# Performance work log

Hardware: AMD Instinct MI355X
Metric: run time of the kernel (lower is better)

## Reference

```python
"""Hybrid bidirectional encoder block with parallel head groups (Hymba-style).

Per layer l (DEPTH layers, weights stacked on a leading DEPTH axis):
  x = x + 1/2 * SwiGLU_1(RMSNorm(x))                        (macaron half-step FFN)
  u = RMSNorm(x) @ W_in        columns: [c_q | c_kv | k_rope | hyena v, x1, x2]
  a = MLA(c_q, c_kv, k_rope)   (B, S, 8*64)  bidirectional multi-head latent attention
  h = Hyena-2(v, x1, x2)       (B, S, 512)   bidirectional implicit long convolutions
  x = x + (per-head RMSNorm(concat(a, h)) * g) @ W_out      (16 head groups of 64)
  x = x + 1/2 * SwiGLU_2(RMSNorm(x))                        (macaron half-step FFN)
Output: RMSNorm(x).
Inputs: x (BATCH, SEQ, D_MODEL) float32 plus per-layer weights. Output (BATCH, SEQ, D_MODEL).
"""
import math
import jax, jax.numpy as jnp
from jax import lax

D_MODEL = 1024
BATCH = 8
SEQ = 4096
DEPTH = 1

MIX_WIDTH = D_MODEL
HEAD_GROUP_DIM = 64
MLA_HEADS = 8
MLA_NOPE_DIM = 64
MLA_ROPE_DIM = 32
MLA_V_DIM = HEAD_GROUP_DIM
MLA_Q_RANK = 256
MLA_KV_RANK = 128
ROPE_THETA = 10000.0
Q_BLOCK = 128
HYENA_CHANNELS = MIX_WIDTH - MLA_HEADS * MLA_V_DIM
HYENA_GROUPS = HYENA_CHANNELS // HEAD_GROUP_DIM
HYENA_ORDER = 2
SHORT_CONV = 3
FILTER_BANDS = 16
FILTER_EMB = 2 * FILTER_BANDS + 1
FILTER_HIDDEN = 64
DECAY_TARGET = 1e-2
FAST_DECAY_PCT = 0.3
SLOW_DECAY_PCT = 1.5
MAX_DECAY = math.log(DECAY_TARGET) / FAST_DECAY_PCT
MIN_DECAY = math.log(DECAY_TARGET) / SLOW_DECAY_PCT
N_GROUPS = MLA_HEADS + HYENA_GROUPS
IN_COLS = MLA_Q_RANK + MLA_KV_RANK + MLA_ROPE_DIM + (HYENA_ORDER + 1) * HYENA_CHANNELS
IN_SPLITS = (MLA_Q_RANK, MLA_Q_RANK + MLA_KV_RANK, MLA_Q_RANK + MLA_KV_RANK + MLA_ROPE_DIM)
FFN_HIDDEN = 2816
FFN_RES = 0.5
EPS = 1e-6


def rmsnorm(x, g):
    xf = x.astype(jnp.float32)
    y = xf * lax.rsqrt(jnp.mean(xf * xf, axis=-1, keepdims=True) + EPS)
    return y.astype(x.dtype) * g


def swiglu(x, w_gate, w_up, w_down):
    return (jax.nn.silu(x @ w_gate) * (x @ w_up)) @ w_down


def rope_tables(seq):
    inv = 1.0 / (ROPE_THETA ** (jnp.arange(0, MLA_ROPE_DIM, 2, dtype=jnp.float32) / MLA_ROPE_DIM))
    ang = jnp.arange(seq, dtype=jnp.float32)[:, None] * inv[None, :]
    return jnp.cos(ang), jnp.sin(ang)


def apply_rope(x, cos, sin):
    half = x.shape[-1] // 2
    x1, x2 = x[..., :half], x[..., half:]
    cos = cos.astype(x.dtype)
    sin = sin.astype(x.dtype)
    return jnp.concatenate([x1 * cos - x2 * sin, x1 * sin + x2 * cos], axis=-1)


def mla(c_q, c_kv, k_rope, q_norm_g, w_uq, kv_norm_g, w_ukv):
    """Bidirectional MLA. c_q (B,S,Q_RANK), c_kv (B,S,KV_RANK), k_rope (B,S,ROPE)."""
    B, S, _ = c_q.shape
    q = (rmsnorm(c_q, q_norm_g) @ w_uq).reshape(B, S, MLA_HEADS, MLA_NOPE_DIM + MLA_ROPE_DIM)
    kv = (rmsnorm(c_kv, kv_norm_g) @ w_ukv).reshape(B, S, MLA_HEADS, MLA_NOPE_DIM + MLA_V_DIM)
    q_nope, q_pe = q[..., :MLA_NOPE_DIM], q[..., MLA_NOPE_DIM:]
    k_nope, v = kv[..., :MLA_NOPE_DIM], kv[..., MLA_NOPE_DIM:]
    cos, sin = rope_tables(S)
    q_pe = apply_rope(q_pe, cos[:, None, :], sin[:, None, :])
    k_pe = apply_rope(k_rope, cos, sin)
    scale = (MLA_NOPE_DIM + MLA_ROPE_DIM) ** -0.5
    q = jnp.concatenate([q_nope, q_pe], axis=-1) * scale
    k = jnp.concatenate([k_nope, jnp.broadcast_to(k_pe[:, :, None, :], (B, S, MLA_HEADS, MLA_ROPE_DIM))], axis=-1)
    n_blk = S // Q_BLOCK
    q_blocks = q.reshape(B, n_blk, Q_BLOCK, MLA_HEADS, q.shape[-1]).transpose(1, 0, 2, 3, 4)

    def attend(qb):
        s = jnp.einsum('bqhd,bkhd->bhqk', qb, k).astype(jnp.float32)
        p = jax.nn.softmax(s, axis=-1).astype(v.dtype)
        return jnp.einsum('bhqk,bkhd->bqhd', p, v)

    out = lax.map(attend, q_blocks)
    return out.transpose(1, 0, 2, 3, 4).reshape(B, S, MLA_HEADS * MLA_V_DIM)


def short_conv(u, w, b):
    """Centred depthwise conv of width SHORT_CONV. u (B,S,C), w (SHORT_CONV,C)."""
    S = u.shape[1]
    pad = SHORT_CONV // 2
    up = jnp.pad(u, ((0, 0), (pad, SHORT_CONV - 1 - pad), (0, 0)))
    y = b
    for tap in range(SHORT_CONV):
        y = y + up[:, tap:tap + S] * w[tap]
    return y


def hyena_filters(L, w1, b1, w2, b2, w3, freq):
    """Implicit bidirectional filters; returns rfft of length-2L kernels, (L+1, ORDER, C)."""
    f32 = jnp.float32
    pos = jnp.arange(L, dtype=f32)
    t = pos / max(L - 1, 1)
    bands = jnp.linspace(1e-4, FILTER_BANDS - 1, FILTER_BANDS, dtype=f32)
    ang = (2.0 * math.pi * pos / L)[:, None] * bands[None, :]
    z = jnp.concatenate([t[:, None], jnp.cos(ang), -jnp.sin(ang)], axis=-1)
    fr = freq.astype(f32)
    h = jnp.sin(fr * (z @ w1.astype(f32) + b1.astype(f32)))
    h = jnp.sin(fr * (h @ w2.astype(f32) + b2.astype(f32)))
    h = h @ w3.astype(f32)
    deltas = jnp.abs(jnp.linspace(MIN_DECAY, MAX_DECAY, HYENA_CHANNELS, dtype=f32))
    decay = jnp.exp(-t[:, None] * deltas[None, :])
    h = h.reshape(L, HYENA_ORDER, 2, HYENA_CHANNELS) * decay[:, None, None, :]
    h_fwd, h_bwd = h[:, :, 0], h[:, :, 1]
    k = jnp.concatenate([h_fwd, jnp.zeros((1, HYENA_ORDER, HYENA_CHANNELS), f32), h_bwd[:0:-1]], axis=0)
    k = k / jnp.sum(jnp.abs(k), axis=0, keepdims=True)
    return jnp.fft.rfft(k, axis=0)


def fftconv(u, k_f, d):
    """Bidirectional linear convolution via zero-padded FFT plus skip. u (B,L,C)."""
    L = u.shape[1]
    uf32 = u.astype(jnp.float32)
    u_f = jnp.fft.rfft(uf32, n=2 * L, axis=1)
    y = jnp.fft.irfft(u_f * k_f[None], n=2 * L, axis=1)[:, :L]
    return (y + uf32 * d.astype(jnp.float32)).astype(u.dtype)


def hyena(u, conv_w, conv_b, w1, b1, w2, b2, w3, freq, d_skip):
    """Order-2 Hyena: z1 = v, z2 = x1 * (h1 * z1), y = x2 * (h2 * z2)."""
    L = u.shape[1]
    u = short_conv(u, conv_w, conv_b)
    v, x1, x2 = jnp.split(u, HYENA_ORDER + 1, axis=-1)
    k_f = hyena_filters(L, w1, b1, w2, b2, w3, freq)
    z = fftconv(v, k_f[:, 0], d_skip[0]) * x1
    z = fftconv(z, k_f[:, 1], d_skip[1]) * x2
    return z


def setup_inputs(seed: int = 0) -> dict:
    key = jax.random.key(seed)
    ks = iter(jax.random.split(key, 40))

    def nrm(shape, scale):
        return jax.random.normal(next(ks), shape, jnp.float32) * scale

    def gain(shape):
        return 1.0 + nrm(shape, 0.02)

    L_ = DEPTH
    return {
        'x': nrm((BATCH, SEQ, D_MODEL), 1.0),
        'ffn1_norm_g': gain((L_, D_MODEL)),
        'ffn1_w_gate': nrm((L_, D_MODEL, FFN_HIDDEN), D_MODEL ** -0.5),
        'ffn1_w_up': nrm((L_, D_MODEL, FFN_HIDDEN), D_MODEL ** -0.5),
        'ffn1_w_down': nrm((L_, FFN_HIDDEN, D_MODEL), FFN_HIDDEN ** -0.5),
        'mix_norm_g': gain((L_, D_MODEL)),
        'w_in': nrm((L_, D_MODEL, IN_COLS), D_MODEL ** -0.5),
        'q_norm_g': gain((L_, MLA_Q_RANK)),
        'w_uq': nrm((L_, MLA_Q_RANK, MLA_HEADS * (MLA_NOPE_DIM + MLA_ROPE_DIM)), MLA_Q_RANK ** -0.5),
        'kv_norm_g': gain((L_, MLA_KV_RANK)),
        'w_ukv': nrm((L_, MLA_KV_RANK, MLA_HEADS * (MLA_NOPE_DIM + MLA_V_DIM)), MLA_KV_RANK ** -0.5),
        'hyena_conv_w': nrm((L_, SHORT_CONV, (HYENA_ORDER + 1) * HYENA_CHANNELS), SHORT_CONV ** -0.5),
        'hyena_conv_b': nrm((L_, (HYENA_ORDER + 1) * HYENA_CHANNELS), 0.01),
        'filt_w1': nrm((L_, FILTER_EMB, FILTER_HIDDEN), FILTER_EMB ** -0.5),
        'filt_b1': nrm((L_, FILTER_HIDDEN), 0.01),
        'filt_w2': nrm((L_, FILTER_HIDDEN, FILTER_HIDDEN), FILTER_HIDDEN ** -0.5),
        'filt_b2': nrm((L_, FILTER_HIDDEN), 0.01),
        'filt_w3': nrm((L_, FILTER_HIDDEN, HYENA_ORDER * 2 * HYENA_CHANNELS), FILTER_HIDDEN ** -0.5),
        'filt_freq': gain((L_, FILTER_HIDDEN)),
        'hyena_d': nrm((L_, HYENA_ORDER, HYENA_CHANNELS), 0.1),
        'head_norm_g': gain((L_, MIX_WIDTH)),
        'w_out': nrm((L_, MIX_WIDTH, D_MODEL), MIX_WIDTH ** -0.5),
        'ffn2_norm_g': gain((L_, D_MODEL)),
        'ffn2_w_gate': nrm((L_, D_MODEL, FFN_HIDDEN), D_MODEL ** -0.5),
        'ffn2_w_up': nrm((L_, D_MODEL, FFN_HIDDEN), D_MODEL ** -0.5),
        'ffn2_w_down': nrm((L_, FFN_HIDDEN, D_MODEL), FFN_HIDDEN ** -0.5),
        'final_norm_g': gain((D_MODEL,)),
    }


def reference(x, ffn1_norm_g, ffn1_w_gate, ffn1_w_up, ffn1_w_down, mix_norm_g, w_in,
              q_norm_g, w_uq, kv_norm_g, w_ukv, hyena_conv_w, hyena_conv_b,
              filt_w1, filt_b1, filt_w2, filt_b2, filt_w3, filt_freq, hyena_d,
              head_norm_g, w_out, ffn2_norm_g, ffn2_w_gate, ffn2_w_up, ffn2_w_down,
              final_norm_g):
    B, S, _ = x.shape
    for l in range(DEPTH):
        x = x + FFN_RES * swiglu(rmsnorm(x, ffn1_norm_g[l]), ffn1_w_gate[l], ffn1_w_up[l], ffn1_w_down[l])
        u = rmsnorm(x, mix_norm_g[l]) @ w_in[l]
        c_q, c_kv, k_rope, u_hy = jnp.split(u, IN_SPLITS, axis=-1)
        a = mla(c_q, c_kv, k_rope, q_norm_g[l], w_uq[l], kv_norm_g[l], w_ukv[l])
        h = hyena(u_hy, hyena_conv_w[l], hyena_conv_b[l], filt_w1[l], filt_b1[l],
                  filt_w2[l], filt_b2[l], filt_w3[l], filt_freq[l], hyena_d[l])
        mix = jnp.concatenate([a, h], axis=-1).reshape(B, S, N_GROUPS, HEAD_GROUP_DIM)
        mix = rmsnorm(mix, head_norm_g[l].reshape(N_GROUPS, HEAD_GROUP_DIM)).reshape(B, S, MIX_WIDTH)
        x = x + mix @ w_out[l]
        x = x + FFN_RES * swiglu(rmsnorm(x, ffn2_norm_g[l]), ffn2_w_gate[l], ffn2_w_up[l], ffn2_w_down[l])
    return rmsnorm(x, final_norm_g)
```

## Files before the change

### kernel.hip

```cpp
#include <hip/hip_runtime.h>
#include <hip/hip_cooperative_groups.h>
#include <cstdio>
namespace cg = cooperative_groups;
namespace pg8 {
#define PG8_LAS __attribute__((address_space(3)))
typedef unsigned short bf16_t;
typedef short bf16x8 __attribute__((ext_vector_type(8)));
typedef float f32x4 __attribute__((ext_vector_type(4)));
typedef unsigned u32x4 __attribute__((ext_vector_type(4)));
constexpr int BM = 256, BK = 64, HALF = 128, HTB = HALF * BK * 2  , STAGE_BYTES = 8 * HTB, NXCD = 8, WGM = 8;

__host__ __device__ __forceinline__ int lds_byte(int r, int c) { const int st = (r >> 4) * 2 + (c >> 5), rr = r & 15, cc = c & 31, ob = rr * 64 + cc * 2; return st * 1024 + (ob ^ (((ob >> 9) & 1) << 5)); }
__host__ __device__ __forceinline__ void stage_rc(int b, int& R, int& C) { const int st = b / 1024, sb = b % 1024, swz = sb ^ (((sb >> 9) & 1) << 5); R = (st >> 1) * 16 + swz / 64; C = (st & 1) * 32 + (swz % 64) / 2; }
__host__ __device__ __forceinline__ int perm32(int rho) { const int n = rho >> 4, i = rho & 15; return 8 * (i >> 2) + 4 * n + (i & 3); }

struct Unit { int pm, pn; };
struct Gemm { const bf16_t* A; const bf16_t* Bt; int M, N, K; };

struct StaticOrder {
    int nM, nN, nwg, G, c;
    __host__ __device__ void init(int M, int N, int G_, int c_) { nM = M / BM; nN = N / BM; nwg = nM * nN; G = G_; c = c_; }
    __host__ __device__ bool next(int i, Unit& u) const {
        const long L = (long)i * G + c; if (L >= nwg) return false;
        int wgid = (int)L; { const int q = nwg / NXCD, r = nwg % NXCD, xcd = wgid % NXCD, off = wgid / NXCD; wgid = (xcd < r ? xcd * (q + 1) : r * (q + 1) + (xcd - r) * q) + off; }
        const int nig = WGM * nN, gid = wgid / nig, fm = gid * WGM, gsz = (nM - fm) < WGM ? (nM - fm) : WGM;
        u.pm = fm + ((wgid % nig) % gsz); u.pn = (wgid % nig) / gsz; return true;
    }
    __device__ __forceinline__ void a_ready(const Unit&) const {}
    __device__ __forceinline__ void done(const Unit&) const {}
};
typedef unsigned u32x2 __attribute__((ext_vector_type(2)));
typedef __bf16 bf16x2_t __attribute__((ext_vector_type(2)));
typedef float f32x2_t __attribute__((ext_vector_type(2)));
__device__ __forceinline__ unsigned pk2(float lo, float hi) { f32x2_t v = {lo, hi}; bf16x2_t b = __builtin_convertvector(v, bf16x2_t); return __builtin_bit_cast(unsigned, b); }
__device__ __forceinline__ float silu_mul(float g, float u) { return g * __builtin_amdgcn_rcpf(1.0f + __expf(-g)) * u; }
struct EpiSwiGLU {
    static constexpr bool PERM = true, AFTER_DRAIN = false;
    bf16_t* H; int ldh;
    __device__ __forceinline__ void operator()(const f32x4 (&acc)[2][2][4][2], const Unit& u, int wr, int wc, int fr, int fq) const {
        const int row0 = u.pm * BM + wr * 64 + fr, col0 = u.pn * HALF + wc * 32 + 8 * fq;
#pragma unroll
        for (int ai = 0; ai < 2; ++ai)
#pragma unroll
            for (int m = 0; m < 4; ++m) { bf16_t* rowp = H + (size_t)(row0 + ai * HALF + m * 16) * ldh + col0;
                const f32x4 g0 = acc[ai][0][m][0], g1 = acc[ai][0][m][1], u0 = acc[ai][1][m][0], u1 = acc[ai][1][m][1];
                u32x4 w; w.x = pk2(silu_mul(g0[0], u0[0]), silu_mul(g0[1], u0[1])); w.y = pk2(silu_mul(g0[2], u0[2]), silu_mul(g0[3], u0[3]));
                w.z = pk2(silu_mul(g1[0], u1[0]), silu_mul(g1[1], u1[1])); w.w = pk2(silu_mul(g1[2], u1[2]), silu_mul(g1[3], u1[3]));
                *(u32x4*)rowp = w; }
    }
};
struct EpiResid {
    static constexpr bool PERM = false, AFTER_DRAIN = false;
    const float* base; float* out; int ldc; float alpha;
    __device__ __forceinline__ void operator()(const f32x4 (&acc)[2][2][4][2], const Unit& u, int wr, int wc, int fr, int fq) const {
        const int row0 = u.pm * BM + wr * 64 + fr, col0 = u.pn * BM + wc * 32 + 4 * fq;
#pragma unroll
        for (int ai = 0; ai < 2; ++ai)
#pragma unroll
            for (int m = 0; m < 4; ++m) { const size_t off = (size_t)(row0 + ai * HALF + m * 16) * ldc + col0;
#pragma unroll
                for (int bj = 0; bj < 2; ++bj)
#pragma unroll
                    for (int n = 0; n < 2; ++n) { const size_t o = off + bj * HALF + n * 16; const f32x4 b = *(const f32x4*)(base + o); *(f32x4*)(out + o) = b + alpha * acc[ai][bj][m][n]; }
                asm volatile("" ::: "memory"); }
    }
};
struct EpiUA {
    static constexpr bool PERM = false, AFTER_DRAIN = true;
    bf16_t* CQN; bf16_t* CKVN; bf16_t* KPE; const float* qg; const float* kvg; const f32x2_t* tab;
    __device__ __forceinline__ void fused(f32x4 (&acc)[2][2][4][2], const Unit& u, int wr, int wc, int fr, int fq, PG8_LAS unsigned char* lds, int wid, int lane) const {
        PG8_LAS float* P = (PG8_LAS float*)lds;
        const bool isq = (u.pn == 0);
#pragma unroll
        for (int ai = 0; ai < 2; ++ai)
#pragma unroll
            for (int m = 0; m < 4; ++m) { float sq = 0.f;
#pragma unroll
                for (int bj = 0; bj < 2; ++bj) if (isq || bj == 0)
#pragma unroll
                    for (int n = 0; n < 2; ++n) { const f32x4 v = acc[ai][bj][m][n]; sq += (v[0] * v[0] + v[1] * v[1]) + (v[2] * v[2] + v[3] * v[3]); }
                sq += __shfl_xor(sq, 16); sq += __shfl_xor(sq, 32);
                if (fq == 0) P[(ai * HALF + wr * 64 + m * 16 + fr) * 4 + wc] = sq; }
        __syncthreads();
        const float invn = isq ? (1.0f / 256.0f) : (1.0f / 128.0f);
        const int row0 = u.pm * BM + wr * 64 + fr;
#pragma unroll
        for (int ai = 0; ai < 2; ++ai)
#pragma unroll
            for (int m = 0; m < 4; ++m) { const int lr = ai * HALF + wr * 64 + m * 16 + fr, row = u.pm * BM + lr;
                const f32x4 pp = *(const PG8_LAS f32x4*)(P + lr * 4);
                const float rstd = 1.0f / sqrtf(((pp[0] + pp[1]) + (pp[2] + pp[3])) * invn + 1e-6f);
#pragma unroll
                for (int bj = 0; bj < 2; ++bj)
#pragma unroll
                    for (int n = 0; n < 2; ++n) { const int col = bj * HALF + wc * 32 + n * 16 + 4 * fq; const f32x4 v = acc[ai][bj][m][n];
                        u32x2 w = (u32x2){0u, 0u};
                        if (isq) { const f32x4 g = *(const f32x4*)(qg + col); w.x = pk2(v[0] * rstd * g[0], v[1] * rstd * g[1]); w.y = pk2(v[2] * rstd * g[2], v[3] * rstd * g[3]); *(u32x2*)(CQN + (size_t)row * 256 + col) = w; }
                        else { if (bj == 0) { const f32x4 g = *(const f32x4*)(kvg + col); w.x = pk2(v[0] * rstd * g[0], v[1] * rstd * g[1]); w.y = pk2(v[2] * rstd * g[2], v[3] * rstd * g[3]); }
                               *(u32x2*)(CKVN + (size_t)row * 256 + col) = w; } }
                if (!isq && wc == 0) { const int pos = row & 4095; const f32x4 x1 = acc[ai][1][m][0], x2 = acc[ai][1][m][1]; float y1[4], y2[4];
#pragma unroll
                    for (int e = 0; e < 4; ++e) { const f32x2_t cs = tab[pos * 16 + 4 * fq + e]; y1[e] = x1[e] * cs.x - x2[e] * cs.y; y2[e] = x1[e] * cs.y + x2[e] * cs.x; }
                    u32x2 a; a.x = pk2(y1[0], y1[1]); a.y = pk2(y1[2], y1[3]); u32x2 b; b.x = pk2(y2[0], y2[1]); b.y = pk2(y2[2], y2[3]);
                    *(u32x2*)(KPE + (size_t)row * 32 + 4 * fq) = a; *(u32x2*)(KPE + (size_t)row * 32 + 16 + 4 * fq) = b; }
                asm volatile("" ::: "memory"); }
        __syncthreads();
    }
};
struct EpiF32 {
    static constexpr bool PERM = false, AFTER_DRAIN = false;
    float* C; int ldc;
    __device__ __forceinline__ void operator()(const f32x4 (&acc)[2][2][4][2], const Unit& u, int wr, int wc, int fr, int fq) const {
        const int row0 = u.pm * BM + wr * 64 + fr, col0 = u.pn * BM + wc * 32 + 4 * fq;
#pragma unroll
        for (int ai = 0; ai < 2; ++ai)
#pragma unroll
            for (int m = 0; m < 4; ++m) { float* rowp = C + (size_t)(row0 + ai * HALF + m * 16) * ldc + col0;
#pragma unroll
                for (int bj = 0; bj < 2; ++bj)
#pragma unroll
                    for (int n = 0; n < 2; ++n) *(f32x4*)(rowp + bj * HALF + n * 16) = acc[ai][bj][m][n]; }
    }
};
struct EpiBf16P {
    static constexpr bool PERM = true, AFTER_DRAIN = false;
    bf16_t* O; size_t ldc;
    __device__ __forceinline__ void operator()(const f32x4 (&acc)[2][2][4][2], const Unit& u, int wr, int wc, int fr, int fq) const {
        const int row0 = u.pm * BM + wr * 64 + fr, col0 = u.pn * BM + wc * 32 + 8 * fq;
#pragma unroll
        for (int ai = 0; ai < 2; ++ai)
#pragma unroll
            for (int m = 0; m < 4; ++m) { bf16_t* rowp = O + (size_t)(row0 + ai * HALF + m * 16) * ldc + col0;
#pragma unroll
                for (int bj = 0; bj < 2; ++bj) { const f32x4 v0 = acc[ai][bj][m][0], v1 = acc[ai][bj][m][1];
                    u32x4 w; w.x = pk2(v0[0], v0[1]); w.y = pk2(v0[2], v0[3]); w.z = pk2(v1[0], v1[1]); w.w = pk2(v1[2], v1[3]);
                    *(u32x4*)(rowp + bj * HALF) = w; } }
    }
};
struct EpiQ {
    static constexpr bool PERM = false, AFTER_DRAIN = false;
    bf16_t* Q; const f32x2_t* tab; float scale;
    __device__ __forceinline__ void operator()(const f32x4 (&acc)[2][2][4][2], const Unit& u, int wr, int wc, int fr, int fq) const {
        const int row0 = u.pm * BM + wr * 64 + fr, colb = u.pn * BM + wc * 32;
#pragma unroll
        for (int ai = 0; ai < 2; ++ai)
#pragma unroll
            for (int m = 0; m < 4; ++m) { const int row = row0 + ai * HALF + m * 16, pos = row & 4095;
#pragma unroll
                for (int bj = 0; bj < 2; ++bj) { const int cgp = colb + bj * HALF; const bool pe = ((cgp >> 5) % 3) == 2;
                    f32x4 a = acc[ai][bj][m][0], b = acc[ai][bj][m][1];
                    if (pe) {
#pragma unroll
                        for (int e = 0; e < 4; ++e) { const f32x2_t cs = tab[pos * 16 + 4 * fq + e]; const float x1 = a[e], x2 = b[e]; a[e] = x1 * cs.x - x2 * cs.y; b[e] = x1 * cs.y + x2 * cs.x; } }
                    a = a * scale; b = b * scale;
                    bf16_t* qp = Q + (size_t)row * 768 + cgp + 4 * fq;
                    u32x2 w0; w0.x = pk2(a[0], a[1]); w0.y = pk2(a[2], a[3]); *(u32x2*)qp = w0;
                    u32x2 w1; w1.x = pk2(b[0], b[1]); w1.y = pk2(b[2], b[3]); *(u32x2*)(qp + 16) = w1;
                    asm volatile("" ::: "memory"); } }
    }
};
template <class Epi, class Sched>
__device__ __forceinline__ void gemm_phase(PG8_LAS unsigned char* lds, const Gemm g, const Sched& S, const Epi& E) {
    const int tid = threadIdx.x, wid = __builtin_amdgcn_readfirstlane(tid >> 6), lane = tid & 63, wr = wid >> 2, wc = wid & 3, fr = lane & 15, fq = lane >> 4;
    const int K = g.K, nt = K / BK;
    unsigned voffA[2], voffB[2];
#pragma unroll
    for (int i = 0; i < 2; ++i) { int R, C; stage_rc(tid * 16 + i * 8192, R, C); const int Rb = Epi::PERM ? ((R & ~31) + perm32(R & 31)) : R;
        voffA[i] = (unsigned)(R * K + C) * 2u; voffB[i] = (unsigned)(Rb * K + C) * 2u; }
    const size_t kstep = (size_t)(BK * 2);
    const size_t hstep = (size_t)HALF * K * 2;
    const size_t tstep = 2 * hstep;
    const unsigned ldsw = (unsigned)wid * 1024u;
    const int aoff = lds_byte(wr * 64 + fr, fq * 8), boff = lds_byte(wc * 32 + fr, fq * 8);
#define PG8_SA(b, h) (((b) * 2 + (h)) * HTB)
#define PG8_SB(b, h) ((4 + (b) * 2 + (h)) * HTB)
#define PG8_STAGE(bufoff, gbase, voff) do { _Pragma("unroll") for (int _i = 0; _i < 2; ++_i) \
        __builtin_amdgcn_global_load_lds((const unsigned*)((const char*)(gbase) + (voff)[_i]), (PG8_LAS unsigned*)(lds + (bufoff) + ldsw + _i * 8192), 16, 0, 0); } while (0)
#define PG8_LDA(dst, b, h) do { _Pragma("unroll") for (int m = 0; m < 4; ++m) _Pragma("unroll") for (int k = 0; k < 2; ++k) dst[m][k] = *(const PG8_LAS bf16x8*)(lds + PG8_SA(b, h) + aoff + m * 2048 + k * 1024); } while (0)
#define PG8_LDB(dst, b, h) do { _Pragma("unroll") for (int n = 0; n < 2; ++n) _Pragma("unroll") for (int k = 0; k < 2; ++k) dst[n][k] = *(const PG8_LAS bf16x8*)(lds + PG8_SB(b, h) + boff + n * 2048 + k * 1024); } while (0)
#define PG8_MMA(ai, bj, At, Bt) do { __builtin_amdgcn_s_setprio(1); _Pragma("unroll") for (int m = 0; m < 4; ++m) _Pragma("unroll") for (int n = 0; n < 2; ++n) _Pragma("unroll") for (int k = 0; k < 2; ++k) \
        acc[ai][bj][m][n] = __builtin_amdgcn_mfma_f32_16x16x32_bf16(Bt[n][k], At[m][k], acc[ai][bj][m][n], 0, 0, 0); __builtin_amdgcn_s_setprio(0); } while (0)
#define PG8_WAIT_V(n) asm volatile("s_waitcnt vmcnt(" #n ")" ::: "memory")
#define PG8_WAIT_L(n) asm volatile("s_waitcnt lgkmcnt(" #n ")" ::: "memory")
#define PG8_BAR __builtin_amdgcn_s_barrier()
#define PG8_SCHED __builtin_amdgcn_sched_barrier(0)
    Unit cur, nxt; int ui = 0;
    if (!S.next(0, cur)) return;
    f32x4 acc[2][2][4][2];
#pragma unroll
    for (int a = 0; a < 2; ++a)
#pragma unroll
        for (int b = 0; b < 2; ++b)
#pragma unroll
            for (int m = 0; m < 4; ++m)
#pragma unroll
                for (int n = 0; n < 2; ++n) acc[a][b][m][n] = (f32x4){0.f, 0.f, 0.f, 0.f};
    bf16x8 At[4][2], B0[2][2], B1[2][2];
    const char* cA = (const char*)g.A + (size_t)cur.pm * tstep; const char* cB = (const char*)g.Bt + (size_t)cur.pn * tstep;
    S.a_ready(cur);
    PG8_STAGE(PG8_SB(0, 0), cB, voffB); PG8_STAGE(PG8_SA(0, 0), cA, voffA); PG8_STAGE(PG8_SB(0, 1), cB + hstep, voffB); PG8_STAGE(PG8_SA(0, 1), cA + hstep, voffA);
    if (wr == 1) PG8_BAR;
    PG8_WAIT_V(4); PG8_BAR;
    PG8_STAGE(PG8_SB(1, 0), cB + kstep, voffB); PG8_STAGE(PG8_SA(1, 0), cA + kstep, voffA); PG8_STAGE(PG8_SB(1, 1), cB + hstep + kstep, voffB);
    PG8_WAIT_V(6); PG8_BAR;
    for (;;) {
        const bool has_next = S.next(ui + 1, nxt);
        const char* nA = has_next ? (const char*)g.A + (size_t)nxt.pm * tstep : cA; const char* nB = has_next ? (const char*)g.Bt + (size_t)nxt.pn * tstep : cB;
        for (int t = 0; t < nt; t += 2) {
            const bool last = (t == nt - 2);
            const char* a1 = cA + (size_t)(t + 1) * kstep;
            const char* a2 = last ? nA : cA + (size_t)(t + 2) * kstep; const char* b2 = last ? nB : cB + (size_t)(t + 2) * kstep;
            const char* a3 = a2 + kstep; const char* b3 = b2 + kstep;
            if (last && has_next) S.a_ready(nxt);
            PG8_LDB(B0, 0, 0); PG8_SCHED; PG8_LDA(At, 0, 0); PG8_STAGE(PG8_SA(1, 1), a1 + hstep, voffA);
            PG8_WAIT_L(8); PG8_BAR; PG8_WAIT_L(0); PG8_MMA(0, 0, At, B0); PG8_BAR; PG8_SCHED;
            PG8_LDB(B1, 0, 1); PG8_STAGE(PG8_SB(0, 0), b2, voffB);
            PG8_BAR; PG8_WAIT_L(0); PG8_MMA(0, 1, At, B1); PG8_BAR;
            PG8_LDA(At, 0, 1); PG8_STAGE(PG8_SA(0, 0), a2, voffA);
            PG8_BAR; PG8_WAIT_L(0); PG8_MMA(1, 0, At, B0); PG8_BAR; PG8_SCHED;
            PG8_STAGE(PG8_SB(0, 1), b2 + hstep, voffB);
            PG8_WAIT_V(6); PG8_BAR; PG8_MMA(1, 1, At, B1); PG8_BAR;
            PG8_LDB(B0, 1, 0); PG8_SCHED; PG8_LDA(At, 1, 0); PG8_STAGE(PG8_SA(0, 1), a2 + hstep, voffA);
            PG8_WAIT_L(8); PG8_BAR; PG8_WAIT_L(0); PG8_MMA(0, 0, At, B0); PG8_BAR; PG8_SCHED;
            PG8_LDB(B1, 1, 1); PG8_STAGE(PG8_SB(1, 0), b3, voffB);
            PG8_BAR; PG8_WAIT_L(0); PG8_MMA(0, 1, At, B1); PG8_BAR;
            PG8_LDA(At, 1, 1); PG8_STAGE(PG8_SA(1, 0), a3, voffA);
            PG8_BAR; PG8_WAIT_L(0); PG8_MMA(1, 0, At, B0); PG8_BAR; PG8_SCHED;
            PG8_STAGE(PG8_SB(1, 1), b3 + hstep, voffB);
            PG8_WAIT_V(6); PG8_BAR; PG8_MMA(1, 1, At, B1); PG8_BAR;
        }
        if constexpr (!Epi::AFTER_DRAIN) { E(acc, cur, wr, wc, fr, fq); S.done(cur); }
        if (!has_next) break;
#pragma unroll
        for (int a = 0; a < 2; ++a)
#pragma unroll
            for (int b = 0; b < 2; ++b)
#pragma unroll
                for (int m = 0; m < 4; ++m)
#pragma unroll
                    for (int n = 0; n < 2; ++n) acc[a][b][m][n] = (f32x4){0.f, 0.f, 0.f, 0.f};
        cur = nxt; cA = nA; cB = nB; ++ui;
    }
    PG8_WAIT_V(0);
    if (wr == 0) PG8_BAR;
    PG8_BAR;
    if constexpr (Epi::AFTER_DRAIN) { E.fused(acc, cur, wr, wc, fr, fq, lds, wid, lane); S.done(cur); }
#undef PG8_SA
#undef PG8_SB
#undef PG8_STAGE
#undef PG8_LDA
#undef PG8_LDB
#undef PG8_MMA
#undef PG8_WAIT_V
#undef PG8_WAIT_L
#undef PG8_BAR
#undef PG8_SCHED
}
}

#define LAS __attribute__((address_space(3)))
using pg8::bf16_t; using pg8::bf16x8; using pg8::f32x4; using pg8::u32x4; using pg8::u32x2; using pg8::f32x2_t; using pg8::pk2;
typedef float f32x16 __attribute__((ext_vector_type(16)));
constexpr int MTOK = 32768, DM = 1024, FFH = 2816, SEQ = 4096, NB = 8;
constexpr float EPSN = 1e-6f;
constexpr size_t MiB = 1u << 20;
constexpr size_t WS_CTL = 0, WS_BAR = 16384, CTL_ZERO = 32768;
constexpr size_t WS_W1GU = 2 * MiB, WS_W1D = 13 * MiB, WS_W2GU = 19 * MiB, WS_W2D = 30 * MiB;
constexpr size_t WS_WINA = 36 * MiB, WS_WINB = 37 * MiB, WS_WUQ = 40 * MiB, WS_WUK = 41 * MiB, WS_WUV = 41 * MiB + 512 * 1024, WS_WOUT = 42 * MiB;
constexpr size_t WS_ROPE = 44 * MiB, WS_FILT = 46 * MiB, WS_XN = 80 * MiB, WS_H = 144 * MiB;
constexpr size_t WS_UA = 144 * MiB, WS_UT = 208 * MiB, WS_KPE = 304 * MiB;
constexpr size_t WS_CQN = 320 * MiB, WS_CKVN = 336 * MiB, WS_Q = 352 * MiB  , WS_KN = 448 * MiB, WS_VT = 480 * MiB, WS_HYT = WS_UA  , WS_END = 512 * MiB;
constexpr size_t WS_MIXN = WS_XN;
constexpr int LDS_BYTES = 147456;
constexpr int NPHASE = 14;

__device__ __forceinline__ float wave_sum(float v) {
#pragma unroll
    for (int o = 1; o < 64; o <<= 1) v += __shfl_xor(v, o);
    return v;
}
__device__ __forceinline__ float bf2f(unsigned short b) { return __uint_as_float(((unsigned)b) << 16); }
__device__ __forceinline__ f32x16 mfma32(bf16x8 a, bf16x8 b, f32x16 c) { return __builtin_amdgcn_mfma_f32_32x32x16_bf16(a, b, c, 0, 0, 0); }
__device__ __forceinline__ void sincos_rr(float x, float& sn, float& cs) {
    const float n = rintf(x * 0.15915494309189535f);
    float r = fmaf(-n, 6.2831854820251465f, x); r = fmaf(-n, -1.7484555314695172e-7f, r);
    sn = __sinf(r); cs = __cosf(r);
}
#define LDS_WAIT() asm volatile("s_waitcnt lgkmcnt(0)" ::: "memory")

struct Params { const float* in[27]; float* out; unsigned char* ws; int ph_lo, ph_hi; };

__device__ __forceinline__ void tr_item(const float* src, int ldsrc, int scol0, int k0, bool valid, bf16_t* dst, int lddst, int drow0, LAS float* scr, int lane) {
    if (valid) {
#pragma unroll 8
        for (int i = 0; i < 32; ++i) { const int kk = 2 * i + (lane >> 5); scr[kk * 33 + (lane & 31)] = src[(size_t)(k0 + kk) * ldsrc + scol0 + (lane & 31)]; }
    } else {
#pragma unroll 8
        for (int i = 0; i < 32; ++i) { const int kk = 2 * i + (lane >> 5); scr[kk * 33 + (lane & 31)] = 0.f; }
    }
    LDS_WAIT();
    const int c = lane & 7;
#pragma unroll
    for (int j = 0; j < 4; ++j) { const int n = (lane >> 3) + 8 * j; const LAS float* s = scr + (8 * c) * 33 + n;
        u32x4 o; o.x = pk2(s[0 * 33], s[1 * 33]); o.y = pk2(s[2 * 33], s[3 * 33]); o.z = pk2(s[4 * 33], s[5 * 33]); o.w = pk2(s[6 * 33], s[7 * 33]);
        *(u32x4*)(dst + (size_t)(drow0 + n) * lddst + k0 + 8 * c) = o; }
    LDS_WAIT();
}

__device__ __forceinline__ void rms_rows2_bf16(const float* xa, const float* xb, const float* g, bf16_t* oa, bf16_t* ob, int lane) {
    const f32x4* ra = (const f32x4*)xa + lane; const f32x4* rb = (const f32x4*)xb + lane; const f32x4* gr = (const f32x4*)g + lane;
    f32x4 va[4], vb[4]; float sa = 0.f, sb = 0.f;
// ... 335 lines not shown
            if (og + 1u == (tg + 1u) * nx) xb_add(&bar[XB_TOPGEN], 1u);
            else XB_SPIN(xb_ld(&bar[XB_TOPGEN]) == tg, bar);
            __builtin_amdgcn_fence(__ATOMIC_ACQUIRE, "agent");
            xb_add(&bar[XB_XGEN(b.x)], 1u);
            asm volatile("s_waitcnt vmcnt(0)" ::: "memory");
        } else {
            XB_SPIN(xb_ld(&bar[XB_XGEN(b.x)]) == gen, bar);
            __builtin_amdgcn_fence(__ATOMIC_ACQUIRE, "agent");
            asm volatile("s_waitcnt vmcnt(0)" ::: "memory");
        }
    }
    __syncthreads();
}

__global__ void __launch_bounds__(512) fwd_megakernel(Params p) {
    extern __shared__ __attribute__((aligned(16))) unsigned char lds_raw[];
    LAS unsigned char* lds = (LAS unsigned char*)lds_raw;
    cg::grid_group grid = cg::this_grid();
    const int tid = threadIdx.x, lane = tid & 63, wave = __builtin_amdgcn_readfirstlane(tid >> 6);
    const int G = gridDim.x, bx = blockIdx.x;
    const int vcu = (G % 8 == 0) ? (bx % 8) * (G / 8) + bx / 8 : bx;
    const int gw = vcu * 8 + wave, NGW = G * 8;
    unsigned char* ws = p.ws;
    const int lo = p.ph_lo, hi = p.ph_hi;
    const bool fuse5 = (G == 256) && (lo <= 4 && 5 < hi);
    volatile LAS unsigned* bst = (volatile LAS unsigned*)(lds + LDS_BYTES - 64);
    if (tid < 2) bst[tid] = 0u;
    __syncthreads();
    const XcdBarrier xbar = xcd_barrier_post((unsigned*)(ws + WS_BAR), bst);
#ifndef P0SEL
#define P0SEL 15
#endif
#ifndef REPMASK
#define REPMASK 0
#endif
#define NREP(k) ((((REPMASK) >> (k)) & 1) ? 2 : 1)
#ifndef P6SEL
#define P6SEL 7
#endif
#ifndef PHMASK
#define PHMASK 0xffff
#endif
#define IN(k) (((PHMASK >> (k)) & 1) && lo <= (k) && (k) < hi)
#define SEAM(k) do { if (IN(k) && IN((k) + 1)) { if ((k) == 0) grid.sync(); else xcd_barrier(xbar); if ((REPMASK >> 15) & 1) xcd_barrier(xbar); } } while (0)
    bf16_t* XN = (bf16_t*)(ws + WS_XN); bf16_t* HB = (bf16_t*)(ws + WS_H);

    if (IN(0)) {
        LAS float* scr = (LAS float*)(lds + wave * 16384);
        constexpr int I_GU = 16 * 176, I_D = 44 * 32, I_INA = 16 * 16, I_INB = 16 * 48, I_UQ = 4 * 24, I_UK = 4 * 16, I_OUT = 16 * 32;
        constexpr int NITEMS = 2 * (I_GU + I_D) + I_INA + I_INB + I_UQ + 2 * I_UK + I_OUT;
        for (int rep = 0; rep < NREP(0); ++rep) if (P0SEL & 1) for (int it = gw; it < NITEMS; it += NGW) {
            int r = it;
            bool done = false;
#pragma unroll
            for (int f = 0; f < 2; ++f) {
                if (done) break;
                const float* wg = p.in[f ? 23 : 2]; const float* wu = p.in[f ? 24 : 3]; const float* wd = p.in[f ? 25 : 4];
                bf16_t* GU = (bf16_t*)(ws + (f ? WS_W2GU : WS_W1GU)); bf16_t* DD = (bf16_t*)(ws + (f ? WS_W2D : WS_W1D));
                if (r < I_GU) { const int kb = r / 176, nb = r - kb * 176, pn = nb >> 3, rb = nb & 7;
                    tr_item(rb < 4 ? wg : wu, FFH, 128 * pn + 32 * (rb & 3), 64 * kb, true, GU, DM, 32 * nb, scr, lane); done = true; break; }
                r -= I_GU;
                if (r < I_D) { const int kb = r / 32, nb = r - kb * 32; tr_item(wd, DM, 32 * nb, 64 * kb, true, DD, FFH, 32 * nb, scr, lane); done = true; break; }
                r -= I_D;
            }
            if (done) continue;
            if (r < I_INA) { const int kb = r / 16, nb = r - kb * 16; tr_item(p.in[6], 1952, 32 * nb, 64 * kb, nb < 13, (bf16_t*)(ws + WS_WINA), DM, 32 * nb, scr, lane); continue; } r -= I_INA;
            if (r < I_INB) { const int kb = r / 48, nb = r - kb * 48; tr_item(p.in[6], 1952, 416 + 32 * nb, 64 * kb, true, (bf16_t*)(ws + WS_WINB), DM, 32 * nb, scr, lane); continue; } r -= I_INB;
            if (r < I_UQ) { const int kb = r / 24, nb = r - kb * 24; tr_item(p.in[8], 768, 32 * nb, 64 * kb, true, (bf16_t*)(ws + WS_WUQ), 256, 32 * nb, scr, lane); continue; } r -= I_UQ;
            if (r < I_UK) { const int kb = r / 16, nb = r - kb * 16; tr_item(p.in[10], 1024, 128 * (nb >> 1) + 32 * (nb & 1), 64 * kb, kb < 2, (bf16_t*)(ws + WS_WUK), 256, 32 * nb, scr, lane); continue; } r -= I_UK;
            if (r < I_UK) { const int kb = r / 16, nb = r - kb * 16; tr_item(p.in[10], 1024, 128 * (nb >> 1) + 64 + 32 * (nb & 1), 64 * kb, kb < 2, (bf16_t*)(ws + WS_WUV), 256, 32 * nb, scr, lane); continue; } r -= I_UK;
            { const int kb = r / 32, nb = r - kb * 32; tr_item(p.in[21], DM, 32 * nb, 64 * kb, true, (bf16_t*)(ws + WS_WOUT), DM, 32 * nb, scr, lane); }
        }
        if (P0SEL & 2) { f32x2_t* tab = (f32x2_t*)(ws + WS_ROPE);
          for (int idx = gw * 64 + lane; idx < SEQ * 16; idx += NGW * 64) { const int s = idx >> 4, i = idx & 15;
              const float inv = exp2f(-(float)i * 0.8304820237218406f); const float ang = (float)s * inv; float sn, cs; sincos_rr(ang, sn, cs); tab[idx] = (f32x2_t){cs, sn}; } }
        __syncthreads();
        if (P0SEL & 4) for (int pb = bx; pb < 256; pb += G) filter_block(p, lds, pb, tid);
        for (int rep = 0; rep < NREP(13); ++rep) if (P0SEL & 8) for (int m = gw; m + NGW < MTOK; m += 2 * NGW) rms_rows2_bf16(p.in[0] + (size_t)m * DM, p.in[0] + (size_t)(m + NGW) * DM, p.in[1], XN + (size_t)m * DM, XN + (size_t)(m + NGW) * DM, lane);
    }
    SEAM(0);
    if (IN(1)) for (int rep = 0; rep < NREP(1); ++rep) { __syncthreads(); pg8::Gemm g{XN, (const bf16_t*)(ws + WS_W1GU), MTOK, 2 * FFH, DM}; pg8::StaticOrder S; S.init(MTOK, 2 * FFH, G, bx);
        pg8::EpiSwiGLU E{HB, FFH}; pg8::gemm_phase<pg8::EpiSwiGLU, pg8::StaticOrder>(lds, g, S, E); }
    SEAM(1);
    if (IN(2)) for (int rep = 0; rep < NREP(2); ++rep) { __syncthreads(); pg8::Gemm g{HB, (const bf16_t*)(ws + WS_W1D), MTOK, DM, FFH}; pg8::StaticOrder S; S.init(MTOK, DM, G, bx);
        pg8::EpiResid E{p.in[0], p.out, DM, 0.5f}; pg8::gemm_phase<pg8::EpiResid, pg8::StaticOrder>(lds, g, S, E); }
    SEAM(2);
    if (IN(3)) for (int rep = 0; rep < NREP(3); ++rep) { for (int m = gw; m + NGW < MTOK; m += 2 * NGW) rms_rows2_bf16(p.out + (size_t)m * DM, p.out + (size_t)(m + NGW) * DM, p.in[5], XN + (size_t)m * DM, XN + (size_t)(m + NGW) * DM, lane); }
    SEAM(3);
    if (IN(4)) for (int rep = 0; rep < NREP(4); ++rep) { __syncthreads();
        if (fuse5) { pg8::Gemm g{XN, (const bf16_t*)(ws + WS_WINA), MTOK, 512, DM}; pg8::StaticOrder S; S.init(MTOK, 512, G, bx);
          pg8::EpiUA E{(bf16_t*)(ws + WS_CQN), (bf16_t*)(ws + WS_CKVN), (bf16_t*)(ws + WS_KPE), p.in[7], p.in[9], (const f32x2_t*)(ws + WS_ROPE)};
          pg8::gemm_phase<pg8::EpiUA, pg8::StaticOrder>(lds, g, S, E); }
        else { pg8::Gemm g{XN, (const bf16_t*)(ws + WS_WINA), MTOK, 512, DM}; pg8::StaticOrder S; S.init(MTOK, 512, G, bx);
          pg8::EpiF32 E{(float*)(ws + WS_UA), 512}; pg8::gemm_phase<pg8::EpiF32, pg8::StaticOrder>(lds, g, S, E); }
        { pg8::Gemm g{(const bf16_t*)(ws + WS_WINB), XN, 1536, MTOK, DM}; pg8::StaticOrder S; S.init(1536, MTOK, G, bx);
          pg8::EpiBf16P E{(bf16_t*)(ws + WS_UT), (size_t)MTOK}; pg8::gemm_phase<pg8::EpiBf16P, pg8::StaticOrder>(lds, g, S, E); } }
    SEAM(4);
    if (IN(5) && !fuse5) for (int rep = 0; rep < NREP(5); ++rep) {
        const float* UA = (const float*)(ws + WS_UA); bf16_t* CQN = (bf16_t*)(ws + WS_CQN); bf16_t* CKVN = (bf16_t*)(ws + WS_CKVN); bf16_t* KPE = (bf16_t*)(ws + WS_KPE);
        const f32x2_t* tab = (const f32x2_t*)(ws + WS_ROPE);
        const f32x4 gq = ((const f32x4*)p.in[7])[lane]; const f32x4 gk = lane < 32 ? ((const f32x4*)p.in[9])[lane] : (f32x4){0.f, 0.f, 0.f, 0.f};
        for (int row = gw; row < MTOK; row += NGW) {
            const f32x4* ur = (const f32x4*)(UA + (size_t)row * 512);
            const f32x4 a = ur[lane], bq = ur[64 + lane];
            const float rq = 1.0f / sqrtf(wave_sum((a.x * a.x + a.y * a.y) + (a.z * a.z + a.w * a.w)) * (1.0f / 256.0f) + EPSN);
            u32x2 w; w.x = pk2(a.x * rq * gq.x, a.y * rq * gq.y); w.y = pk2(a.z * rq * gq.z, a.w * rq * gq.w);
            *((u32x2*)(CQN + (size_t)row * 256) + lane) = w;
            const float skv = lane < 32 ? (bq.x * bq.x + bq.y * bq.y) + (bq.z * bq.z + bq.w * bq.w) : 0.f;
            const float rkv = 1.0f / sqrtf(wave_sum(skv) * (1.0f / 128.0f) + EPSN);
            u32x2 wk = (u32x2){0u, 0u};
            if (lane < 32) { wk.x = pk2(bq.x * rkv * gk.x, bq.y * rkv * gk.y); wk.y = pk2(bq.z * rkv * gk.z, bq.w * rkv * gk.w); }
            *((u32x2*)(CKVN + (size_t)row * 256) + lane) = wk;
            f32x4 pr; pr.x = __shfl_xor(bq.x, 4); pr.y = __shfl_xor(bq.y, 4); pr.z = __shfl_xor(bq.z, 4); pr.w = __shfl_xor(bq.w, 4);
            if (lane >= 32 && lane < 40) { const int pos = row & 4095; const bool first = lane < 36; const int i0 = 4 * ((lane - 32) & 3);
                float ov[4];
#pragma unroll
                for (int e = 0; e < 4; ++e) { const f32x2_t cs = tab[pos * 16 + i0 + e]; const float x1 = first ? bq[e] : pr[e], x2 = first ? pr[e] : bq[e]; ov[e] = first ? x1 * cs.x - x2 * cs.y : x1 * cs.y + x2 * cs.x; }
                u32x2 wo; wo.x = pk2(ov[0], ov[1]); wo.y = pk2(ov[2], ov[3]);
                *(u32x2*)(KPE + (size_t)row * 32 + 4 * (lane - 32)) = wo; }
        }
    }
    if (!fuse5) SEAM(5);
    if (IN(6)) for (int rep = 0; rep < NREP(6); ++rep) { __syncthreads();
        if (P6SEL & 1) { pg8::Gemm g{(const bf16_t*)(ws + WS_CQN), (const bf16_t*)(ws + WS_WUQ), MTOK, 768, 256}; pg8::StaticOrder S; S.init(MTOK, 768, G, bx);
          pg8::EpiF32 E{(float*)(ws + WS_Q), 768}; pg8::gemm_phase<pg8::EpiF32, pg8::StaticOrder>(lds, g, S, E); }
        if (P6SEL & 2) { pg8::Gemm g{(const bf16_t*)(ws + WS_CKVN), (const bf16_t*)(ws + WS_WUK), MTOK, 512, 256}; pg8::StaticOrder S; S.init(MTOK, 512, G, bx);
          pg8::EpiBf16P E{(bf16_t*)(ws + WS_KN), (size_t)512}; pg8::gemm_phase<pg8::EpiBf16P, pg8::StaticOrder>(lds, g, S, E); }
        if (P6SEL & 4) { pg8::Gemm g{(const bf16_t*)(ws + WS_WUV), (const bf16_t*)(ws + WS_CKVN), 512, MTOK, 256}; pg8::StaticOrder S; S.init(512, MTOK, G, bx);
          pg8::EpiBf16P E{(bf16_t*)(ws + WS_VT), (size_t)MTOK}; pg8::gemm_phase<pg8::EpiBf16P, pg8::StaticOrder>(lds, g, S, E); } }
    SEAM(6);
    if (IN(7)) { __syncthreads();
        for (int rep = 0; rep < NREP(7); ++rep) for (int u = vcu; u < 1024; u += G) attn_unit(p, lds, u, tid, lane, wave);
        __syncthreads();
        for (int rep = 0; rep < NREP(14); ++rep) for (int c = bx; c < 512; c += G) hyena_channel(p, lds, c, tid, lane, wave);
    }
    SEAM(7);
    if (IN(8)) for (int rep = 0; rep < NREP(8); ++rep) {
        const bf16_t* HYT = (const bf16_t*)(ws + WS_HYT); bf16_t* MIXN = (bf16_t*)(ws + WS_MIXN); const float* hg = p.in[20] + 512;
        for (int it = gw; it < 8 * (MTOK / 64); it += NGW) { const int grp = it & 7, row = (it >> 3) * 64 + lane;
            float v[64]; float ss = 0.f;
#pragma unroll
            for (int cc = 0; cc < 64; ++cc) { v[cc] = bf2f(HYT[(size_t)(64 * grp + cc) * MTOK + row]); ss += v[cc] * v[cc]; }
            const float rstd = 1.0f / sqrtf(ss * (1.0f / 64.0f) + EPSN);
            bf16_t* dst = MIXN + (size_t)row * 1024 + 512 + 64 * grp;
#pragma unroll
            for (int k = 0; k < 8; ++k) { const float* gp = hg + 64 * grp + 8 * k;
                u32x4 w; w.x = pk2(v[8 * k] * rstd * gp[0], v[8 * k + 1] * rstd * gp[1]); w.y = pk2(v[8 * k + 2] * rstd * gp[2], v[8 * k + 3] * rstd * gp[3]);
                w.z = pk2(v[8 * k + 4] * rstd * gp[4], v[8 * k + 5] * rstd * gp[5]); w.w = pk2(v[8 * k + 6] * rstd * gp[6], v[8 * k + 7] * rstd * gp[7]);
                *(u32x4*)(dst + 8 * k) = w; } }
    }
    SEAM(8);
    if (IN(9)) { __syncthreads(); pg8::Gemm g{(const bf16_t*)(ws + WS_MIXN), (const bf16_t*)(ws + WS_WOUT), MTOK, DM, DM}; pg8::StaticOrder S; S.init(MTOK, DM, G, bx);
        pg8::EpiResid E{p.out, p.out, DM, 1.0f}; pg8::gemm_phase<pg8::EpiResid, pg8::StaticOrder>(lds, g, S, E); }
    SEAM(9);
    if (IN(10)) for (int rep = 0; rep < NREP(10); ++rep) { for (int m = gw; m + NGW < MTOK; m += 2 * NGW) rms_rows2_bf16(p.out + (size_t)m * DM, p.out + (size_t)(m + NGW) * DM, p.in[22], XN + (size_t)m * DM, XN + (size_t)(m + NGW) * DM, lane); }
    SEAM(10);
    if (IN(11)) for (int rep = 0; rep < NREP(11); ++rep) { __syncthreads(); pg8::Gemm g{XN, (const bf16_t*)(ws + WS_W2GU), MTOK, 2 * FFH, DM}; pg8::StaticOrder S; S.init(MTOK, 2 * FFH, G, bx);
        pg8::EpiSwiGLU E{HB, FFH}; pg8::gemm_phase<pg8::EpiSwiGLU, pg8::StaticOrder>(lds, g, S, E); }
    SEAM(11);
    if (IN(12)) { __syncthreads(); pg8::Gemm g{HB, (const bf16_t*)(ws + WS_W2D), MTOK, DM, FFH}; pg8::StaticOrder S; S.init(MTOK, DM, G, bx);
        pg8::EpiResid E{p.out, p.out, DM, 0.5f}; pg8::gemm_phase<pg8::EpiResid, pg8::StaticOrder>(lds, g, S, E); }
    SEAM(12);
    if (IN(13)) {
        const f32x4* gr = (const f32x4*)p.in[26] + lane;
        for (int m = gw; m + NGW < MTOK; m += 2 * NGW) { f32x4* xr = (f32x4*)(p.out + (size_t)m * DM) + lane; f32x4* yr = (f32x4*)(p.out + (size_t)(m + NGW) * DM) + lane; f32x4 v[4], w[4]; float s = 0.f, t = 0.f;
#pragma unroll
            for (int j = 0; j < 4; ++j) { v[j] = xr[64 * j]; w[j] = yr[64 * j]; }
#pragma unroll
            for (int j = 0; j < 4; ++j) { s += (v[j].x * v[j].x + v[j].y * v[j].y) + (v[j].z * v[j].z + v[j].w * v[j].w); t += (w[j].x * w[j].x + w[j].y * w[j].y) + (w[j].z * w[j].z + w[j].w * w[j].w); }
            const float rs = 1.0f / sqrtf(wave_sum(s) * (1.0f / DM) + EPSN), rt = 1.0f / sqrtf(wave_sum(t) * (1.0f / DM) + EPSN);
#pragma unroll
            for (int j = 0; j < 4; ++j) { const f32x4 gv = gr[64 * j]; xr[64 * j] = v[j] * rs * gv; yr[64 * j] = w[j] * rt * gv; } }
    }
#undef IN
#undef SEAM
}

#ifndef ONE_LAUNCH
#define ONE_LAUNCH 1
#endif
extern "C" void kernel_launch(void* const* d_in, const int* in_sizes, int n_in, void* d_out, int out_size, void* d_ws, size_t ws_size, hipStream_t stream) {
    static int grid = 0;
    if (grid == 0) {
        if (n_in != 27 || ws_size < WS_END) { fprintf(stderr, "kernel_launch: unexpected n_in %d or ws_size %zu\n", n_in, ws_size); grid = -1; return; }
        int dev = 0, cus = 0, per_cu = 0;
        (void)hipGetDevice(&dev); (void)hipDeviceGetAttribute(&cus, hipDeviceAttributeMultiprocessorCount, dev);
        if (hipFuncSetAttribute((const void*)fwd_megakernel, hipFuncAttributeMaxDynamicSharedMemorySize, LDS_BYTES) != hipSuccess) { fprintf(stderr, "kernel_launch: hipFuncSetAttribute failed\n"); grid = -1; return; }
        if (hipOccupancyMaxActiveBlocksPerMultiprocessor(&per_cu, (const void*)fwd_megakernel, 512, LDS_BYTES) != hipSuccess || per_cu < 1) { fprintf(stderr, "kernel_launch: occupancy query says %d\n", per_cu); (void)hipGetLastError(); grid = -1; return; }
        grid = cus;
    }
    if (grid < 0) return;
    (void)hipMemsetAsync((char*)d_ws + WS_CTL, 0, CTL_ZERO, stream);
    Params p{};
    for (int i = 0; i < 27; ++i) p.in[i] = (const float*)d_in[i];
    p.out = (float*)d_out; p.ws = (unsigned char*)d_ws;
#if ONE_LAUNCH
    p.ph_lo = 0; p.ph_hi = NPHASE;
    void* args[] = {&p};
    hipError_t e = hipLaunchCooperativeKernel((const void*)fwd_megakernel, dim3(grid), dim3(512), args, LDS_BYTES, stream);
    if (e != hipSuccess) fprintf(stderr, "cooperative launch failed: %s (grid %d)\n", hipGetErrorString(e), grid);
#else
    for (int k = 0; k < NPHASE; ++k) { p.ph_lo = k; p.ph_hi = k + 1; hipLaunchKernelGGL(fwd_megakernel, dim3(grid), dim3(512), LDS_BYTES, stream, p); }
#endif
}
```

Before: 2.279 ms.

## Store SwiGLU hidden activations in tiled layout for down-projection A loads

The SwiGLU epilogue now writes the hidden activation buffer in a blocked layout of 256-row by 64-column tiles, each stored contiguously. The down-projection GEMMs read A through a new a_tiled flag with matching strides, so each stage load pulls a contiguous chunk instead of strided rows. This targets better DRAM and cache locality for the large FFN hidden operand. It couples the producer and consumer layouts and adds per-GEMM stride selection.

```diff
diff --git a/kernel.hip b/kernel.hip
--- a/kernel.hip
+++ b/kernel.hip
@@ -15,7 +15,7 @@
 __host__ __device__ __forceinline__ int perm32(int rho) { const int n = rho >> 4, i = rho & 15; return 8 * (i >> 2) + 4 * n + (i & 3); }
 
 struct Unit { int pm, pn; };
-struct Gemm { const bf16_t* A; const bf16_t* Bt; int M, N, K; };
+struct Gemm { const bf16_t* A; const bf16_t* Bt; int M, N, K; int a_tiled = 0; };
 
 struct StaticOrder {
     int nM, nN, nwg, G, c;
@@ -42,7 +42,8 @@
 #pragma unroll
         for (int ai = 0; ai < 2; ++ai)
 #pragma unroll
-            for (int m = 0; m < 4; ++m) { bf16_t* rowp = H + (size_t)(row0 + ai * HALF + m * 16) * ldh + col0;
+            for (int m = 0; m < 4; ++m) {
+                bf16_t* rowp = H + (size_t)u.pm * BM * ldh + (size_t)(col0 >> 6) * (BM * BK) + (size_t)(wr * 64 + fr + ai * HALF + m * 16) * BK + (col0 & 63);
                 const f32x4 g0 = acc[ai][0][m][0], g1 = acc[ai][0][m][1], u0 = acc[ai][1][m][0], u1 = acc[ai][1][m][1];
                 u32x4 w; w.x = pk2(silu_mul(g0[0], u0[0]), silu_mul(g0[1], u0[1])); w.y = pk2(silu_mul(g0[2], u0[2]), silu_mul(g0[3], u0[3]));
                 w.z = pk2(silu_mul(g1[0], u1[0]), silu_mul(g1[1], u1[1])); w.w = pk2(silu_mul(g1[2], u1[2]), silu_mul(g1[3], u1[3]));
@@ -166,10 +167,10 @@
     unsigned voffA[2], voffB[2];
 #pragma unroll
     for (int i = 0; i < 2; ++i) { int R, C; stage_rc(tid * 16 + i * 8192, R, C); const int Rb = Epi::PERM ? ((R & ~31) + perm32(R & 31)) : R;
-        voffA[i] = (unsigned)(R * K + C) * 2u; voffB[i] = (unsigned)(Rb * K + C) * 2u; }
-    const size_t kstep = (size_t)(BK * 2);
-    const size_t hstep = (size_t)HALF * K * 2;
-    const size_t tstep = 2 * hstep;
+        voffA[i] = (unsigned)(R * (g.a_tiled ? BK : K) + C) * 2u; voffB[i] = (unsigned)(Rb * K + C) * 2u; }
+    const size_t kstepB = (size_t)(BK * 2), kstepA = g.a_tiled ? (size_t)BM * BK * 2 : kstepB;
+    const size_t hstepB = (size_t)HALF * K * 2, hstepA = g.a_tiled ? (size_t)HALF * BK * 2 : hstepB;
+    const size_t tstepB = 2 * hstepB, tstepA = tstepB;
     const unsigned ldsw = (unsigned)wid * 1024u;
     const int aoff = lds_byte(wr * 64 + fr, fq * 8), boff = lds_byte(wc * 32 + fr, fq * 8);
 #define PG8_SA(b, h) (((b) * 2 + (h)) * HTB)
@@ -196,37 +197,37 @@
 #pragma unroll
                 for (int n = 0; n < 2; ++n) acc[a][b][m][n] = (f32x4){0.f, 0.f, 0.f, 0.f};
     bf16x8 At[4][2], B0[2][2], B1[2][2];
-    const char* cA = (const char*)g.A + (size_t)cur.pm * tstep; const char* cB = (const char*)g.Bt + (size_t)cur.pn * tstep;
+    const char* cA = (const char*)g.A + (size_t)cur.pm * tstepA; const char* cB = (const char*)g.Bt + (size_t)cur.pn * tstepB;
     S.a_ready(cur);
-    PG8_STAGE(PG8_SB(0, 0), cB, voffB); PG8_STAGE(PG8_SA(0, 0), cA, voffA); PG8_STAGE(PG8_SB(0, 1), cB + hstep, voffB); PG8_STAGE(PG8_SA(0, 1), cA + hstep, voffA);
+    PG8_STAGE(PG8_SB(0, 0), cB, voffB); PG8_STAGE(PG8_SA(0, 0), cA, voffA); PG8_STAGE(PG8_SB(0, 1), cB + hstepB, voffB); PG8_STAGE(PG8_SA(0, 1), cA + hstepA, voffA);
     if (wr == 1) PG8_BAR;
     PG8_WAIT_V(4); PG8_BAR;
-    PG8_STAGE(PG8_SB(1, 0), cB + kstep, voffB); PG8_STAGE(PG8_SA(1, 0), cA + kstep, voffA); PG8_STAGE(PG8_SB(1, 1), cB + hstep + kstep, voffB);
+    PG8_STAGE(PG8_SB(1, 0), cB + kstepB, voffB); PG8_STAGE(PG8_SA(1, 0), cA + kstepA, voffA); PG8_STAGE(PG8_SB(1, 1), cB + hstepB + kstepB, voffB);
     PG8_WAIT_V(6); PG8_BAR;
     for (;;) {
         const bool has_next = S.next(ui + 1, nxt);
-        const char* nA = has_next ? (const char*)g.A + (size_t)nxt.pm * tstep : cA; const char* nB = has_next ? (const char*)g.Bt + (size_t)nxt.pn * tstep : cB;
+        const char* nA = has_next ? (const char*)g.A + (size_t)nxt.pm * tstepA : cA; const char* nB = has_next ? (const char*)g.Bt + (size_t)nxt.pn * tstepB : cB;
         for (int t = 0; t < nt; t += 2) {
             const bool last = (t == nt - 2);
-            const char* a1 = cA + (size_t)(t + 1) * kstep;
-            const char* a2 = last ? nA : cA + (size_t)(t + 2) * kstep; const char* b2 = last ? nB : cB + (size_t)(t + 2) * kstep;
-            const char* a3 = a2 + kstep; const char* b3 = b2 + kstep;
+            const char* a1 = cA + (size_t)(t + 1) * kstepA;
+            const char* a2 = last ? nA : cA + (size_t)(t + 2) * kstepA; const char* b2 = last ? nB : cB + (size_t)(t + 2) * kstepB;
+            const char* a3 = a2 + kstepA; const char* b3 = b2 + kstepB;
             if (last && has_next) S.a_ready(nxt);
-            PG8_LDB(B0, 0, 0); PG8_SCHED; PG8_LDA(At, 0, 0); PG8_STAGE(PG8_SA(1, 1), a1 + hstep, voffA);
+            PG8_LDB(B0, 0, 0); PG8_SCHED; PG8_LDA(At, 0, 0); PG8_STAGE(PG8_SA(1, 1), a1 + hstepA, voffA);
             PG8_WAIT_L(8); PG8_BAR; PG8_WAIT_L(0); PG8_MMA(0, 0, At, B0); PG8_BAR; PG8_SCHED;
             PG8_LDB(B1, 0, 1); PG8_STAGE(PG8_SB(0, 0), b2, voffB);
             PG8_BAR; PG8_WAIT_L(0); PG8_MMA(0, 1, At, B1); PG8_BAR;
             PG8_LDA(At, 0, 1); PG8_STAGE(PG8_SA(0, 0), a2, voffA);
             PG8_BAR; PG8_WAIT_L(0); PG8_MMA(1, 0, At, B0); PG8_BAR; PG8_SCHED;
-            PG8_STAGE(PG8_SB(0, 1), b2 + hstep, voffB);
+            PG8_STAGE(PG8_SB(0, 1), b2 + hstepB, voffB);
             PG8_WAIT_V(6); PG8_BAR; PG8_MMA(1, 1, At, B1); PG8_BAR;
-            PG8_LDB(B0, 1, 0); PG8_SCHED; PG8_LDA(At, 1, 0); PG8_STAGE(PG8_SA(0, 1), a2 + hstep, voffA);
+            PG8_LDB(B0, 1, 0); PG8_SCHED; PG8_LDA(At, 1, 0); PG8_STAGE(PG8_SA(0, 1), a2 + hstepA, voffA);
             PG8_WAIT_L(8); PG8_BAR; PG8_WAIT_L(0); PG8_MMA(0, 0, At, B0); PG8_BAR; PG8_SCHED;
             PG8_LDB(B1, 1, 1); PG8_STAGE(PG8_SB(1, 0), b3, voffB);
             PG8_BAR; PG8_WAIT_L(0); PG8_MMA(0, 1, At, B1); PG8_BAR;
             PG8_LDA(At, 1, 1); PG8_STAGE(PG8_SA(1, 0), a3, voffA);
             PG8_BAR; PG8_WAIT_L(0); PG8_MMA(1, 0, At, B0); PG8_BAR; PG8_SCHED;
-            PG8_STAGE(PG8_SB(1, 1), b3 + hstep, voffB);
+            PG8_STAGE(PG8_SB(1, 1), b3 + hstepB, voffB);
             PG8_WAIT_V(6); PG8_BAR; PG8_MMA(1, 1, At, B1); PG8_BAR;
         }
         if constexpr (!Epi::AFTER_DRAIN) { E(acc, cur, wr, wc, fr, fq); S.done(cur); }
@@ -728,7 +729,7 @@
     if (IN(1)) for (int rep = 0; rep < NREP(1); ++rep) { __syncthreads(); pg8::Gemm g{XN, (const bf16_t*)(ws + WS_W1GU), MTOK, 2 * FFH, DM}; pg8::StaticOrder S; S.init(MTOK, 2 * FFH, G, bx);
         pg8::EpiSwiGLU E{HB, FFH}; pg8::gemm_phase<pg8::EpiSwiGLU, pg8::StaticOrder>(lds, g, S, E); }
     SEAM(1);
-    if (IN(2)) for (int rep = 0; rep < NREP(2); ++rep) { __syncthreads(); pg8::Gemm g{HB, (const bf16_t*)(ws + WS_W1D), MTOK, DM, FFH}; pg8::StaticOrder S; S.init(MTOK, DM, G, bx);
+    if (IN(2)) for (int rep = 0; rep < NREP(2); ++rep) { __syncthreads(); pg8::Gemm g{HB, (const bf16_t*)(ws + WS_W1D), MTOK, DM, FFH, 1}; pg8::StaticOrder S; S.init(MTOK, DM, G, bx);
         pg8::EpiResid E{p.in[0], p.out, DM, 0.5f}; pg8::gemm_phase<pg8::EpiResid, pg8::StaticOrder>(lds, g, S, E); }
     SEAM(2);
     if (IN(3)) for (int rep = 0; rep < NREP(3); ++rep) { for (int m = gw; m + NGW < MTOK; m += 2 * NGW) rms_rows2_bf16(p.out + (size_t)m * DM, p.out + (size_t)(m + NGW) * DM, p.in[5], XN + (size_t)m * DM, XN + (size_t)(m + NGW) * DM, lane); }
@@ -804,7 +805,7 @@
     if (IN(11)) for (int rep = 0; rep < NREP(11); ++rep) { __syncthreads(); pg8::Gemm g{XN, (const bf16_t*)(ws + WS_W2GU), MTOK, 2 * FFH, DM}; pg8::StaticOrder S; S.init(MTOK, 2 * FFH, G, bx);
         pg8::EpiSwiGLU E{HB, FFH}; pg8::gemm_phase<pg8::EpiSwiGLU, pg8::StaticOrder>(lds, g, S, E); }
     SEAM(11);
-    if (IN(12)) { __syncthreads(); pg8::Gemm g{HB, (const bf16_t*)(ws + WS_W2D), MTOK, DM, FFH}; pg8::StaticOrder S; S.init(MTOK, DM, G, bx);
+    if (IN(12)) { __syncthreads(); pg8::Gemm g{HB, (const bf16_t*)(ws + WS_W2D), MTOK, DM, FFH, 1}; pg8::StaticOrder S; S.init(MTOK, DM, G, bx);
         pg8::EpiResid E{p.out, p.out, DM, 0.5f}; pg8::gemm_phase<pg8::EpiResid, pg8::StaticOrder>(lds, g, S, E); }
     SEAM(12);
     if (IN(13)) {
```

Measured after the change: 2.262 ms. No clear change (-0.7%).
